# Performance work log

Hardware: AMD Instinct MI355X
Metric: run time of the kernel (lower is better)

Reference implementation:

```python
import jax, jax.numpy as jnp
from jax import lax
import numpy as np

D_MODEL = 1024
BATCH = 32
SEQ = 256
DEPTH = 2
DEC_BATCH = 8
DEC_SEQ = 4096
PAST_LEN = 512

GRID_W = 64
D_A = 512
CONV_A = 31
D_B = 512
CONV_B = 3
N_HEADS = 8
HEAD_DIM = 64
D_C = N_HEADS * HEAD_DIM
WIN_ROWS = 8
WIN_COLS = 16
Q_BLOCK_COLS = 16
K_BLOCK_COLS = 32
N_COL_BLOCKS = GRID_W // Q_BLOCK_COLS
D_FF = 2816
N_MOD = 9
N_IN = 2 * D_A + 3 * D_B + 3 * D_C + 3 * D_MODEL
CTX_Q_BLOCK = 128
EPS = 1e-6
NEG_INF = -1e30


def _rms(x, g):
    xf = x.astype(jnp.float32)
    y = xf * lax.rsqrt(jnp.mean(jnp.square(xf), axis=-1, keepdims=True) + EPS)
    return (y * g.astype(jnp.float32)).astype(x.dtype)


def _layer_norm(x, g, b):
    xf = x.astype(jnp.float32)
    mu = jnp.mean(xf, axis=-1, keepdims=True)
    xc = xf - mu
    y = xc * lax.rsqrt(jnp.mean(jnp.square(xc), axis=-1, keepdims=True) + EPS)
    return (y * g.astype(jnp.float32) + b.astype(jnp.float32)).astype(x.dtype)


def _swiglu(u, w_gate, w_up, w_down):
    return (jax.nn.silu(u @ w_gate) * (u @ w_up)) @ w_down


def _modulation(cvec, w_ada, b_ada):
    m = (jax.nn.silu(cvec) @ w_ada + b_ada).reshape(cvec.shape[0], N_MOD, D_MODEL)
    return [m[:, i][:, None, :] for i in range(N_MOD)]


def _dwconv(x, w, b=None):
    k = w.shape[0]
    y = lax.conv_general_dilated(
        x, w[:, None, :].astype(x.dtype), window_strides=(1,),
        padding=[(k // 2, k // 2)], dimension_numbers=('NWC', 'WIO', 'NWC'),
        feature_group_count=x.shape[-1])
    return y if b is None else y + b


def _project(u, w_in):
    sizes = [D_A, D_A, D_B, D_B, D_B, D_C, D_C, D_C, D_MODEL, D_MODEL]
    idx = [int(i) for i in np.cumsum(sizes)]
    return jnp.split(u @ w_in, idx, axis=-1)


def _heads(t):
    return t.reshape(*t.shape[:-1], N_HEADS, HEAD_DIM)


def _context_attention(q, k, v):
    b, t = q.shape[:2]
    scale = HEAD_DIM ** -0.5
    qb = q.reshape(b, t // CTX_Q_BLOCK, CTX_Q_BLOCK, N_HEADS, HEAD_DIM).transpose(1, 0, 2, 3, 4)

    def block(qi):
        s = jnp.einsum('bqhd,bkhd->bhqk', qi, k).astype(jnp.float32) * scale
        p = jax.nn.softmax(s, axis=-1).astype(v.dtype)
        return jnp.einsum('bhqk,bkhd->bqhd', p, v)

    o = lax.map(block, qb)
    return o.transpose(1, 0, 2, 3, 4).reshape(b, t, D_C)


def _neighbourhood_attention(q, k, v, k_ctx, v_ctx, rpb):
    b, t = q.shape[:2]
    rows = t // GRID_W
    kr = min(WIN_ROWS, rows)
    n_loc = kr * K_BLOCK_COLS
    scale = HEAD_DIM ** -0.5
    qg = q.reshape(b, rows, N_COL_BLOCKS, Q_BLOCK_COLS, N_HEADS, HEAD_DIM)
    kg = k.reshape(b, rows, GRID_W, N_HEADS, HEAD_DIM)
    vg = v.reshape(b, rows, GRID_W, N_HEADS, HEAD_DIM)
    q_cols = np.arange(GRID_W).reshape(N_COL_BLOCKS, Q_BLOCK_COLS)
    win_start = np.clip(q_cols - WIN_COLS // 2, 0, GRID_W - WIN_COLS)
    blk_start = np.clip(np.arange(N_COL_BLOCKS) * Q_BLOCK_COLS - WIN_COLS // 2, 0, GRID_W - K_BLOCK_COLS)
    k_cols = blk_start[:, None] + np.arange(K_BLOCK_COLS)
    kc = k_cols[:, None, :]
    col_valid = (kc >= win_start[..., None]) & (kc < win_start[..., None] + WIN_COLS)
    mask = jnp.asarray(np.broadcast_to(col_valid[:, :, None, :],
                                       (N_COL_BLOCKS, Q_BLOCK_COLS, kr, K_BLOCK_COLS))
                       .reshape(N_COL_BLOCKS, Q_BLOCK_COLS, n_loc))
    dc = np.clip(kc - q_cols[..., None], -(WIN_COLS - 1), WIN_COLS - 1) + WIN_COLS - 1
    col_bias = rpb[:, :, dc]

    def row(r):
        rs = jnp.clip(r - kr // 2, 0, rows - kr)
        k_rows = lax.dynamic_slice_in_dim(kg, rs, kr, axis=1)
        v_rows = lax.dynamic_slice_in_dim(vg, rs, kr, axis=1)
        k_loc = jnp.take(k_rows, k_cols, axis=2).transpose(0, 2, 1, 3, 4, 5).reshape(
            b, N_COL_BLOCKS, n_loc, N_HEADS, HEAD_DIM)
        v_loc = jnp.take(v_rows, k_cols, axis=2).transpose(0, 2, 1, 3, 4, 5).reshape(
            b, N_COL_BLOCKS, n_loc, N_HEADS, HEAD_DIM)
        dr = rs + jnp.arange(kr) - r + WIN_ROWS - 1
        bias = jnp.take(col_bias, dr, axis=1).transpose(0, 2, 3, 1, 4).reshape(
            N_HEADS, N_COL_BLOCKS, Q_BLOCK_COLS, n_loc)
        qr = lax.dynamic_index_in_dim(qg, r, axis=1, keepdims=False)
        s_loc = jnp.einsum('bjqhd,bjkhd->bhjqk', qr, k_loc).astype(jnp.float32) * scale \
            + bias.astype(jnp.float32)
        s_loc = jnp.where(mask, s_loc, NEG_INF)
        s_ctx = jnp.einsum('bjqhd,bphd->bhjqp', qr, k_ctx).astype(jnp.float32) * scale
        p = jax.nn.softmax(jnp.concatenate([s_loc, s_ctx], axis=-1), axis=-1).astype(v.dtype)
        o = jnp.einsum('bhjqk,bjkhd->bjqhd', p[..., :n_loc], v_loc) \
            + jnp.einsum('bhjqp,bphd->bjqhd', p[..., n_loc:], v_ctx)
        return o.reshape(b, GRID_W, N_HEADS, HEAD_DIM)

    o = lax.map(row, jnp.arange(rows))
    return o.transpose(1, 0, 2, 3, 4).reshape(b, t, D_C)


def _layer(x, mods, p, ctx_kv):
    sh1, sc1, g1, sh2, sc2, g2, sh3, sc3, g3 = mods
    u = _rms(x, p['g_ff1']) * (1 + sc1) + sh1
    x = x + 0.5 * g1 * _swiglu(u, p['w_ff1_gate'], p['w_ff1_up'], p['w_ff1_down'])

    u = _rms(x, p['g_mix']) * (1 + sc2) + sh2
    a_val, a_gate, b_g, c_g, h_b, q, k, v, ga, gb, gc = _project(u, p['w_in'])
    ha = _dwconv(a_val * jax.nn.sigmoid(a_gate), p['conv_a_w'], p['conv_a_b'])
    ya = jax.nn.silu(_layer_norm(ha, p['ln_a_g'], p['ln_a_b'])) @ p['w_a_out']
    yb = (b_g * _dwconv(c_g * h_b, p['conv_b_w'])) @ p['w_b_out']
    q = _rms(_heads(q), p['q_norm_g'])
    k = _rms(_heads(k), p['k_norm_g'])
    v = _heads(v)
    if ctx_kv is None:
        o = _context_attention(q, k, v)
        new_kv = (k, v)
    else:
        o = _neighbourhood_attention(q, k, v, ctx_kv[0], ctx_kv[1], p['rpb'])
        new_kv = None
    yc = o @ p['w_c_out']
    m = jax.nn.sigmoid(ga) * ya + jax.nn.sigmoid(gb) * yb + jax.nn.sigmoid(gc) * yc
    x = x + g2 * (m @ p['w_merge'])

    u = _rms(x, p['g_ff2']) * (1 + sc3) + sh3
    x = x + 0.5 * g3 * _swiglu(u, p['w_ff2_gate'], p['w_ff2_up'], p['w_ff2_down'])
    return x, new_kv


def setup_inputs(seed: int = 0) -> dict:
    key = jax.random.key(seed)
    ks = jax.random.split(key, 32)
    f32 = jnp.float32

    def nrm(k, shape, scale):
        return jax.random.normal(k, shape, f32) * scale

    L, D = DEPTH, D_MODEL
    return {
        "x_prompt": nrm(ks[0], (BATCH, SEQ, D), 1.0),
        "x_sample": nrm(ks[1], (DEC_BATCH, DEC_SEQ, D), 1.0),
        "cache_k": nrm(ks[2], (DEC_BATCH, DEPTH, PAST_LEN, N_HEADS, HEAD_DIM), 1.0),
        "cache_v": nrm(ks[3], (DEC_BATCH, DEPTH, PAST_LEN, N_HEADS, HEAD_DIM), 1.0),
        "c": nrm(ks[4], (DEC_BATCH, D), 1.0),
        "c_ctx": nrm(ks[5], (D,), 1.0),
        "w_ada": nrm(ks[6], (L, D, N_MOD * D), 0.5 * D ** -0.5),
        "b_ada": nrm(ks[7], (L, N_MOD * D), 0.02),
        "g_ff1": 1.0 + nrm(ks[8], (L, D), 0.02),
        "w_ff1_gate": nrm(ks[9], (L, D, D_FF), D ** -0.5),
        "w_ff1_up": nrm(ks[10], (L, D, D_FF), D ** -0.5),
        "w_ff1_down": nrm(ks[11], (L, D_FF, D), D_FF ** -0.5),
        "g_mix": 1.0 + nrm(ks[12], (L, D), 0.02),
        "w_in": nrm(ks[13], (L, D, N_IN), D ** -0.5),
        "conv_a_w": nrm(ks[14], (L, CONV_A, D_A), CONV_A ** -0.5),
        "conv_a_b": nrm(ks[15], (L, D_A), 0.02),
        "ln_a_g": 1.0 + nrm(ks[16], (L, D_A), 0.02),
        "ln_a_b": nrm(ks[17], (L, D_A), 0.02),
        "w_a_out": nrm(ks[18], (L, D_A, D), D_A ** -0.5),
        "conv_b_w": nrm(ks[19], (L, CONV_B, D_B), CONV_B ** -0.5),
        "w_b_out": nrm(ks[20], (L, D_B, D), D_B ** -0.5),
        "q_norm_g": 1.0 + nrm(ks[21], (L, HEAD_DIM), 0.02),
        "k_norm_g": 1.0 + nrm(ks[22], (L, HEAD_DIM), 0.02),
        "rpb": nrm(ks[23], (L, N_HEADS, 2 * WIN_ROWS - 1, 2 * WIN_COLS - 1), 0.1),
        "w_c_out": nrm(ks[24], (L, D_C, D), D_C ** -0.5),
        "w_merge": nrm(ks[25], (L, D, D), D ** -0.5),
        "g_ff2": 1.0 + nrm(ks[26], (L, D), 0.02),
        "w_ff2_gate": nrm(ks[27], (L, D, D_FF), D ** -0.5),
        "w_ff2_up": nrm(ks[28], (L, D, D_FF), D ** -0.5),
        "w_ff2_down": nrm(ks[29], (L, D_FF, D), D_FF ** -0.5),
    }


def reference(x_prompt, x_sample, cache_k, cache_v, c, c_ctx, w_ada, b_ada,
              g_ff1, w_ff1_gate, w_ff1_up, w_ff1_down, g_mix, w_in,
              conv_a_w, conv_a_b, ln_a_g, ln_a_b, w_a_out, conv_b_w, w_b_out,
              q_norm_g, k_norm_g, rpb, w_c_out, w_merge,
              g_ff2, w_ff2_gate, w_ff2_up, w_ff2_down):
    h_ctx = x_prompt
    h_lat = x_sample
    new_ks = []
    new_vs = []
    for l in range(DEPTH):
        p = {
            'g_ff1': g_ff1[l], 'w_ff1_gate': w_ff1_gate[l], 'w_ff1_up': w_ff1_up[l],
            'w_ff1_down': w_ff1_down[l], 'g_mix': g_mix[l], 'w_in': w_in[l],
            'conv_a_w': conv_a_w[l], 'conv_a_b': conv_a_b[l], 'ln_a_g': ln_a_g[l],
            'ln_a_b': ln_a_b[l], 'w_a_out': w_a_out[l], 'conv_b_w': conv_b_w[l],
            'w_b_out': w_b_out[l], 'q_norm_g': q_norm_g[l], 'k_norm_g': k_norm_g[l],
            'rpb': rpb[l], 'w_c_out': w_c_out[l], 'w_merge': w_merge[l],
            'g_ff2': g_ff2[l], 'w_ff2_gate': w_ff2_gate[l], 'w_ff2_up': w_ff2_up[l],
            'w_ff2_down': w_ff2_down[l],
        }
        mods_ctx = _modulation(c_ctx[None, :], w_ada[l], b_ada[l])
        mods_lat = _modulation(c, w_ada[l], b_ada[l])
        h_ctx, kv = _layer(h_ctx, mods_ctx, p, None)
        new_ks.append(kv[0])
        new_vs.append(kv[1])
        h_lat, _ = _layer(h_lat, mods_lat, p, (cache_k[:, l], cache_v[:, l]))
    new_k = jnp.stack(new_ks, axis=1)
    new_v = jnp.stack(new_vs, axis=1)
    return (h_ctx, h_lat, new_k, new_v)
```

## Files before the change

### kernel.hip

```cpp
#include <hip/hip_runtime.h>
#include <hip/hip_cooperative_groups.h>
#include <cstdio>
#include <cstdint>
namespace cg = cooperative_groups;

#define LAS __attribute__((address_space(3)))
typedef unsigned short bf16_t;
typedef short bf16x8 __attribute__((ext_vector_type(8)));
typedef short s16x4 __attribute__((ext_vector_type(4)));
typedef float f32x4 __attribute__((ext_vector_type(4)));
typedef unsigned u32x4 __attribute__((ext_vector_type(4)));
typedef unsigned u32x2 __attribute__((ext_vector_type(2)));

constexpr int DM = 1024, NCTX = 8192, NLAT = 32768, MTOK = NCTX + NLAT;
constexpr int DFF = 2816, NIN = 7168, NMODV = 9, MODW = 9 * 1024;
constexpr int NWAVES = 8, NTHR = 512;
constexpr float EPS = 1e-6f;

constexpr size_t MiB = 1u << 20;
constexpr size_t WS_MODS = 1 * MiB;
constexpr size_t WS_W = 2 * MiB;
constexpr size_t W_GU1 = WS_W, W_D1 = W_GU1 + 11 * MiB, W_IN = W_D1 + 11 * MiB / 2, W_B = W_IN + 14 * MiB, W_C = W_B + MiB, W_A = W_C + MiB,
                 W_M = W_A + MiB, W_GU2 = W_M + 2 * MiB, W_D2 = W_GU2 + 11 * MiB;
constexpr size_t WS_U = 54 * MiB, WS_H = 134 * MiB;
constexpr size_t WS_BG = 134 * MiB, WS_Q = 174 * MiB, WS_AOUT = 214 * MiB, WS_GLU = 254 * MiB, WS_CH = 294 * MiB, WS_K = 334 * MiB, WS_V = 374 * MiB;
constexpr size_t WS_GS = 254 * MiB;
constexpr size_t GS_STRIDE = 80 * MiB / 2, BR_STRIDE = 40 * MiB / 2, WO_STRIDE = MiB / 2;
constexpr size_t WS_CK = 494 * MiB, WS_CV = 502 * MiB, WS_END = 510 * MiB;
static_assert(W_D2 + 11 * MiB / 2 <= WS_U, "weights fit");
constexpr int LDS_BYTES = 147456;

__device__ __forceinline__ unsigned f2bf(float f) { unsigned u = __builtin_bit_cast(unsigned, f); return (u + 0x7fffu + ((u >> 16) & 1u)) >> 16; }
__device__ __forceinline__ unsigned pk2(float lo, float hi) { return f2bf(lo) | (f2bf(hi) << 16); }
typedef float f32x2_t __attribute__((ext_vector_type(2))); typedef __bf16 bf16x2_t __attribute__((ext_vector_type(2)));
__device__ __forceinline__ unsigned cvt_pk_bf16(float lo, float hi) { f32x2_t v = {lo, hi}; bf16x2_t b = __builtin_convertvector(v, bf16x2_t); return __builtin_bit_cast(unsigned, b); }
__device__ __forceinline__ float bflo(unsigned w) { return __uint_as_float(w << 16); }
__device__ __forceinline__ float bfhi(unsigned w) { return __uint_as_float(w & 0xffff0000u); }
__device__ __forceinline__ float sigmoidf_(float x) { return __builtin_amdgcn_rcpf(1.f + __expf(-x)); }
__device__ __forceinline__ float siluf_(float x) { return x * sigmoidf_(x); }
__device__ __forceinline__ float wave_sum(float v) {
#pragma unroll
    for (int o = 1; o < 64; o <<= 1) v += __shfl_xor(v, o);
    return v;
}
__device__ __forceinline__ int opaque_zero() { int z; asm volatile("s_mov_b32 %0, 0" : "=s"(z)); return z; }
__device__ __forceinline__ int opaque_vzero() { int z; asm volatile("v_mov_b32 %0, 0" : "=v"(z)); return z; }
template <class T> __device__ __forceinline__ T* launder_ptr(T* p) { T* r; asm volatile("s_mov_b64 %0, %1" : "=s"(r) : "s"(p)); return r; }
#define LDS_WAIT() asm volatile("s_waitcnt lgkmcnt(0)" ::: "memory")

namespace pg8 {
#define PG8_LAS __attribute__((address_space(3)))
constexpr int BM = 256, BK = 64, HALF = 128, HTB = HALF * BK * 2, STAGE_BYTES = 8 * HTB, NXCD = 8, WGM = 8;
__device__ __forceinline__ int lds_byte(int r, int c) { const int st = (r >> 4) * 2 + (c >> 5), rr = r & 15, cc = c & 31, ob = rr * 64 + cc * 2; return st * 1024 + (ob ^ (((ob >> 9) & 1) << 5)); }
__device__ __forceinline__ void stage_rc(int b, int& R, int& C) { const int st = b / 1024, sb = b % 1024, swz = sb ^ (((sb >> 9) & 1) << 5); R = (st >> 1) * 16 + swz / 64; C = (st & 1) * 32 + (swz % 64) / 2; }
__device__ __forceinline__ int perm32(int rho) { const int n = rho >> 4, i = rho & 15; return 8 * (i >> 2) + 4 * n + (i & 3); }

struct Unit { int pm, pn, seg; };
struct Gemm { const bf16_t* A; const bf16_t* Bt; size_t segA, segB; int M, N, K; };

struct Order {
    int nM, nN, nwg, G, c, nseg;
    __device__ void init(int M, int N, int G_, int c_, int nseg_) { nM = M / BM; nN = N / BM; nwg = nM * nN; G = G_; c = c_; nseg = nseg_; }
    __device__ bool next(int i, Unit& u) const {
        const int tile = i / nseg, seg = i - tile * nseg;
        const long L = (long)tile * G + c; if (L >= nwg) return false;
        int wgid = (int)L; { const int q = nwg / NXCD, r = nwg % NXCD, xcd = wgid % NXCD, off = wgid / NXCD; wgid = (xcd < r ? xcd * (q + 1) : r * (q + 1) + (xcd - r) * q) + off; }
        const int nig = WGM * nN, gid = wgid / nig, fm = gid * WGM, gsz = (nM - fm) < WGM ? (nM - fm) : WGM;
        u.pm = fm + ((wgid % nig) % gsz); u.pn = (wgid % nig) / gsz; u.seg = seg; return true;
    }
};

template <class Epi, bool ALIGN_EPI, bool SP2>
__device__ __forceinline__ void gemm_phase(PG8_LAS unsigned char* lds, const Gemm g, const Order& S, const Epi& E) {
    const int tid = threadIdx.x + opaque_vzero(), wid = __builtin_amdgcn_readfirstlane(tid >> 6), lane = tid & 63, wr = wid >> 2, wc = wid & 3, fr = lane & 15, fq = lane >> 4;
    const int K = g.K, nt = K / BK;
    unsigned voffA[2], voffB[2];
#pragma unroll
    for (int i = 0; i < 2; ++i) { int R, C; stage_rc(tid * 16 + i * 8192, R, C); const int Rb = Epi::PERM ? ((R & ~31) + perm32(R & 31)) : R;
        voffA[i] = (unsigned)(R * K + C) * 2u; voffB[i] = (unsigned)(Rb * K + C) * 2u; }
    const size_t kstep = (size_t)(BK * 2);
    const size_t hstep = (size_t)HALF * K * 2;
    const size_t tstep = 2 * hstep;
    const unsigned ldsw = (unsigned)wid * 1024u;
    const int aoff = lds_byte(wr * 64 + fr, fq * 8), boff = lds_byte(wc * 32 + fr, fq * 8);
#define PG8_SA(b, h) (((b) * 2 + (h)) * HTB)
#define PG8_SB(b, h) ((4 + (b) * 2 + (h)) * HTB)
#define PG8_STAGE(bufoff, gbase, voff) do { _Pragma("unroll") for (int _i = 0; _i < 2; ++_i) \
        __builtin_amdgcn_global_load_lds((const unsigned*)((const char*)(gbase) + (voff)[_i]), (PG8_LAS unsigned*)(lds + (bufoff) + ldsw + _i * 8192), 16, 0, 0); } while (0)
#define PG8_LDA(dst, b, h) do { _Pragma("unroll") for (int m = 0; m < 4; ++m) _Pragma("unroll") for (int k = 0; k < 2; ++k) dst[m][k] = *(const PG8_LAS bf16x8*)(lds + PG8_SA(b, h) + aoff + m * 2048 + k * 1024); } while (0)
#define PG8_LDB(dst, b, h) do { _Pragma("unroll") for (int n = 0; n < 2; ++n) _Pragma("unroll") for (int k = 0; k < 2; ++k) dst[n][k] = *(const PG8_LAS bf16x8*)(lds + PG8_SB(b, h) + boff + n * 2048 + k * 1024); } while (0)
#define PG8_MMA(ai, bj, At, Bt) do { __builtin_amdgcn_s_setprio(1); _Pragma("unroll") for (int m = 0; m < 4; ++m) _Pragma("unroll") for (int n = 0; n < 2; ++n) _Pragma("unroll") for (int k = 0; k < 2; ++k) \
        acc[ai][bj][m][n] = __builtin_amdgcn_mfma_f32_16x16x32_bf16(Bt[n][k], At[m][k], acc[ai][bj][m][n], 0, 0, 0); __builtin_amdgcn_s_setprio(0); } while (0)
#define PG8_WAIT_V(n) asm volatile("s_waitcnt vmcnt(" #n ")" ::: "memory")
#define PG8_WAIT_L(n) asm volatile("s_waitcnt lgkmcnt(" #n ")" ::: "memory")
#define PG8_BAR __builtin_amdgcn_s_barrier()
#define PG8_SCHED __builtin_amdgcn_sched_barrier(0)
    Unit cur, nxt; int ui = 0;
    if (!S.next(0, cur)) return;
    f32x4 acc[2][2][4][2];
#pragma unroll
    for (int a = 0; a < 2; ++a)
#pragma unroll
        for (int b = 0; b < 2; ++b)
#pragma unroll
            for (int m = 0; m < 4; ++m)
#pragma unroll
                for (int n = 0; n < 2; ++n) acc[a][b][m][n] = (f32x4){0.f, 0.f, 0.f, 0.f};
    bf16x8 At[4][2], B0[2][2], B1[2][2];
    const char* cA = (const char*)(g.A + cur.seg * g.segA) + (size_t)cur.pm * tstep; const char* cB = (const char*)(g.Bt + cur.seg * g.segB) + (size_t)cur.pn * tstep;
    if constexpr (SP2) {
        PG8_STAGE(PG8_SB(0, 0), cB, voffB); PG8_STAGE(PG8_SB(0, 1), cB + hstep, voffB); PG8_STAGE(PG8_SA(0, 0), cA, voffA); PG8_STAGE(PG8_SA(0, 1), cA + hstep, voffA);
        if (wr == 1) PG8_BAR;
        PG8_WAIT_V(2); PG8_BAR;
        PG8_STAGE(PG8_SB(1, 0), cB + kstep, voffB); PG8_STAGE(PG8_SA(1, 0), cA + kstep, voffA); PG8_STAGE(PG8_SB(1, 1), cB + hstep + kstep, voffB);
        PG8_WAIT_V(6); PG8_BAR;
    } else {
        PG8_STAGE(PG8_SB(0, 0), cB, voffB); PG8_STAGE(PG8_SA(0, 0), cA, voffA); PG8_STAGE(PG8_SB(0, 1), cB + hstep, voffB); PG8_STAGE(PG8_SA(0, 1), cA + hstep, voffA);
        if (wr == 1) PG8_BAR;
        PG8_WAIT_V(4); PG8_BAR;
        PG8_STAGE(PG8_SB(1, 0), cB + kstep, voffB); PG8_STAGE(PG8_SA(1, 0), cA + kstep, voffA); PG8_STAGE(PG8_SB(1, 1), cB + hstep + kstep, voffB);
        PG8_WAIT_V(6); PG8_BAR;
    }
    for (;;) {
        const bool has_next = S.next(ui + 1, nxt);
        const char* nA = has_next ? (const char*)(g.A + nxt.seg * g.segA) + (size_t)nxt.pm * tstep : cA; const char* nB = has_next ? (const char*)(g.Bt + nxt.seg * g.segB) + (size_t)nxt.pn * tstep : cB;
        for (int t = 0; t < nt; t += 2) {
            const bool last = (t == nt - 2);
            const char* a1 = cA + (size_t)(t + 1) * kstep;
            const char* a2 = last ? nA : cA + (size_t)(t + 2) * kstep; const char* b2 = last ? nB : cB + (size_t)(t + 2) * kstep;
            const char* a3 = a2 + kstep; const char* b3 = b2 + kstep;
            if constexpr (SP2) {
            PG8_LDB(B0, 0, 0); PG8_LDB(B1, 0, 1); PG8_SCHED; PG8_LDA(At, 0, 0); PG8_STAGE(PG8_SA(1, 1), a1 + hstep, voffA);
            PG8_WAIT_V(8); PG8_WAIT_L(0); PG8_BAR; PG8_MMA(0, 0, At, B0); PG8_MMA(0, 1, At, B1); PG8_BAR; PG8_SCHED;
            PG8_LDA(At, 0, 1); PG8_STAGE(PG8_SB(0, 0), b2, voffB); PG8_STAGE(PG8_SB(0, 1), b2 + hstep, voffB); PG8_STAGE(PG8_SA(0, 0), a2, voffA);
            PG8_WAIT_V(8); PG8_WAIT_L(0); PG8_BAR; PG8_MMA(1, 0, At, B0); PG8_MMA(1, 1, At, B1); PG8_BAR; PG8_SCHED;
            PG8_LDB(B0, 1, 0); PG8_LDB(B1, 1, 1); PG8_SCHED; PG8_LDA(At, 1, 0); PG8_STAGE(PG8_SA(0, 1), a2 + hstep, voffA);
            PG8_WAIT_V(8); PG8_WAIT_L(0); PG8_BAR; PG8_MMA(0, 0, At, B0); PG8_MMA(0, 1, At, B1); PG8_BAR; PG8_SCHED;
            PG8_LDA(At, 1, 1); PG8_STAGE(PG8_SB(1, 0), b3, voffB); PG8_STAGE(PG8_SB(1, 1), b3 + hstep, voffB); PG8_STAGE(PG8_SA(1, 0), a3, voffA);
            PG8_WAIT_V(8); PG8_WAIT_L(0); PG8_BAR; PG8_MMA(1, 0, At, B0); PG8_MMA(1, 1, At, B1); PG8_BAR; PG8_SCHED;
            } else {
            PG8_LDB(B0, 0, 0); PG8_SCHED; PG8_LDA(At, 0, 0); PG8_STAGE(PG8_SA(1, 1), a1 + hstep, voffA);
            PG8_WAIT_L(8); PG8_BAR; PG8_WAIT_L(0); PG8_MMA(0, 0, At, B0); PG8_BAR; PG8_SCHED;
            PG8_LDB(B1, 0, 1); PG8_STAGE(PG8_SB(0, 0), b2, voffB);
            PG8_BAR; PG8_WAIT_L(0); PG8_MMA(0, 1, At, B1); PG8_BAR;
            PG8_LDA(At, 0, 1); PG8_STAGE(PG8_SA(0, 0), a2, voffA);
            PG8_BAR; PG8_WAIT_L(0); PG8_MMA(1, 0, At, B0); PG8_BAR; PG8_SCHED;
            PG8_STAGE(PG8_SB(0, 1), b2 + hstep, voffB);
            PG8_WAIT_V(6); PG8_BAR; PG8_MMA(1, 1, At, B1); PG8_BAR;
            PG8_LDB(B0, 1, 0); PG8_SCHED; PG8_LDA(At, 1, 0); PG8_STAGE(PG8_SA(0, 1), a2 + hstep, voffA);
            PG8_WAIT_L(8); PG8_BAR; PG8_WAIT_L(0); PG8_MMA(0, 0, At, B0); PG8_BAR; PG8_SCHED;
// ... 244 lines not shown
}
__device__ __forceinline__ int win_dst(int n) {
    if (n < 512) return 256 * (n >> 7) + (n & 127);
    if (n < 1024) { const int s = n - 512; return 256 * (s >> 7) + 128 + (s & 127); }
    if (n < 1536) return 2048 + (n - 1024);
    if (n < 2048) { const int s = n - 1536; return 1024 + 256 * (s >> 7) + (s & 127); }
    if (n < 2560) { const int s = n - 2048; return 1024 + 256 * (s >> 7) + 128 + (s & 127); }
    if (n < 3584) { const int base = n < 3072 ? 2560 : 3072; const int s = n - base, head = s >> 6, dim = s & 63;
        return base + 256 * (head >> 2) + 128 * (dim >> 5) + 32 * (head & 3) + (dim & 31); }
    return n;
}
__device__ __forceinline__ void convert_weights(const Args& a, int l, unsigned char* lds, int gw, int ngw, int wave, int lane) {
    float* scr = (float*)(lds + wave * 8448);
    unsigned char* ws = (unsigned char*)inp(a, 31);
    constexpr int I_GU = 16 * 88, I_D = 44 * 32, I_IN = 16 * 224, I_O = 8 * 32, I_M = 16 * 32;
    constexpr int NIT = 6 * I_GU + I_IN + 3 * I_O + I_M;
    static_assert(I_GU == I_D, "");
    for (int it = gw; it < NIT; it += ngw) {
        int r = it;
        if (r < 6 * I_GU) {
            const int which = r / I_GU; r -= which * I_GU;
            const int ff = which / 3, kind = which % 3;
            if (kind < 2) {
                const float* W = inp(a, (ff ? 27 : 9) + kind) + (size_t)l * DM * DFF;
                const int kb = r / 88, nb = r % 88, n0 = nb * 32;
                cvt_block(W, DFF, DM, kb * 64, n0, (bf16_t*)(ws + (ff ? W_GU2 : W_GU1)), 256 * (n0 >> 7) + 128 * kind + (n0 & 127), scr, lane);
            } else {
                const float* W = inp(a, ff ? 29 : 11) + (size_t)l * DFF * DM;
                const int kb = r / 32, nb = r % 32;
                cvt_block(W, DM, DFF, kb * 64, nb * 32, (bf16_t*)(ws + (ff ? W_D2 : W_D1)), nb * 32, scr, lane);
            }
            continue;
        }
        r -= 6 * I_GU;
        if (r < I_IN) { const int kb = r / 224, nb = r % 224; cvt_block(inp(a, 13) + (size_t)l * DM * NIN, NIN, DM, kb * 64, nb * 32, (bf16_t*)(ws + W_IN), win_dst(nb * 32), scr, lane); continue; }
        r -= I_IN;
        if (r < 3 * I_O) { const int which = r / I_O; r -= which * I_O; const int kb = r / 32, nb = r % 32;
            const float* W = inp(a, which == 0 ? 18 : (which == 1 ? 20 : 24)) + (size_t)l * 512 * DM;
            cvt_block(W, DM, 512, kb * 64, nb * 32, (bf16_t*)(ws + (which == 0 ? W_A : (which == 1 ? W_B : W_C))), nb * 32, scr, lane); continue; }
        r -= 3 * I_O;
        { const int kb = r / 32, nb = r % 32; cvt_block(inp(a, 25) + (size_t)l * DM * DM, DM, DM, kb * 64, nb * 32, (bf16_t*)(ws + W_M), nb * 32, scr, lane); }
    }
}

__device__ __forceinline__ void compute_mods(const Args& a, unsigned char* lds, int tid, int wave, int lane) {
    float* sT = (float*)lds;
    float* red = (float*)(lds + 49152);
    const float* c = inp(a, 4); const float* cctx = inp(a, 5);
    for (int k = tid; k < DM; k += NTHR) {
        sT[k * 12 + 0] = siluf_(cctx[k]);
#pragma unroll
        for (int v = 1; v < 9; ++v) sT[k * 12 + v] = siluf_(c[(v - 1) * DM + k]);
        sT[k * 12 + 9] = 0.f; sT[k * 12 + 10] = 0.f; sT[k * 12 + 11] = 0.f;
    }
    __syncthreads();
    float* mods = (float*)((unsigned char*)inp(a, 31) + WS_MODS);
    for (int unit = blockIdx.x; unit < 288; unit += gridDim.x) {
        const int l = unit / 144, cb = unit % 144, col = cb * 64 + lane;
        const float* W = inp(a, 6) + (size_t)l * DM * MODW + col;
        float acc[9];
#pragma unroll
        for (int v = 0; v < 9; ++v) acc[v] = 0.f;
#pragma unroll 32
        for (int kk = 0; kk < 128; ++kk) {
            const int k = wave * 128 + kk;
            const float w = W[(size_t)k * MODW];
            const f32x4 s0 = *(const f32x4*)(sT + k * 12), s1 = *(const f32x4*)(sT + k * 12 + 4), s2 = *(const f32x4*)(sT + k * 12 + 8);
            acc[0] += s0[0] * w; acc[1] += s0[1] * w; acc[2] += s0[2] * w; acc[3] += s0[3] * w;
            acc[4] += s1[0] * w; acc[5] += s1[1] * w; acc[6] += s1[2] * w; acc[7] += s1[3] * w; acc[8] += s2[0] * w;
        }
#pragma unroll
        for (int v = 0; v < 9; ++v) red[(wave * 9 + v) * 64 + lane] = acc[v];
        __syncthreads();
        for (int idx = tid; idx < 576; idx += NTHR) {
            const int v = idx >> 6, ln = idx & 63; float s = inp(a, 7)[(size_t)l * MODW + cb * 64 + ln];
#pragma unroll
            for (int w = 0; w < 8; ++w) s += red[(w * 9 + v) * 64 + ln];
            mods[((size_t)l * 9 + v) * MODW + cb * 64 + ln] = s;
        }
        __syncthreads();
    }
}

__device__ __forceinline__ void adaln_phase(const float* in0, const float* in1, const float* g, const float* modl, int ish, bf16_t* U, int gw, int ngw, int lane) {
    static_assert(MTOK % (2 * 256 * NWAVES) == 0, "row pairs");
    for (int row0 = gw; row0 < MTOK; row0 += 2 * ngw) {
        f32x4 x[2][4];
#pragma unroll
        for (int h = 0; h < 2; ++h) { const int row = min(row0 + h * ngw, MTOK - 1); const float* xr = (row < NCTX ? in0 : in1) + (size_t)row * DM;
#pragma unroll
            for (int j = 0; j < 4; ++j) x[h][j] = *(const f32x4*)(xr + 256 * j + 4 * lane); }
#pragma unroll
        for (int h = 0; h < 2; ++h) {
            const int row = row0 + h * ngw; if (row >= MTOK) break;
            const int v = row < NCTX ? 0 : 1 + ((row - NCTX) >> 12);
            const float* sh = modl + (size_t)v * MODW + ish * DM; const float* sc = sh + DM;
            float ss = 0.f;
#pragma unroll
            for (int j = 0; j < 4; ++j) ss += (x[h][j][0] * x[h][j][0] + x[h][j][1] * x[h][j][1]) + (x[h][j][2] * x[h][j][2] + x[h][j][3] * x[h][j][3]);
            const float rinv = __builtin_amdgcn_rsqf(wave_sum(ss) * (1.f / DM) + EPS);
#pragma unroll
            for (int j = 0; j < 4; ++j) {
                const int c = 256 * j + 4 * lane;
                const f32x4 gg = *(const f32x4*)(g + c), s1 = *(const f32x4*)(sc + c), s0 = *(const f32x4*)(sh + c);
                const f32x4 y = x[h][j] * rinv * gg * (s1 + 1.f) + s0;
                u32x2 w; w.x = pk2(y[0], y[1]); w.y = pk2(y[2], y[3]);
                *(u32x2*)(U + (size_t)row * DM + c) = w;
            }
        }
    }
}

namespace att {
constexpr int TK = 128, PITCH = 144, KS_OFF = 0, VS_OFF = TK * PITCH, RPB_OFF = 2 * TK * PITCH, CNT_OFF = RPB_OFF + 15 * 32 * 4, HALF_BYTES = 39936;
static_assert(CNT_OFF + 64 <= HALF_BYTES, "attention LDS map");
typedef short v4i16_t __attribute__((ext_vector_type(4)));
__device__ __forceinline__ s16x4 vtr(const LAS char* p) { return __builtin_bit_cast(s16x4, __builtin_amdgcn_ds_read_tr16_b64_v4i16((LAS v4i16_t*)p)); }

struct TileSrc { const bf16_t* k; const bf16_t* v; };

template <bool LOCAL>
__device__ __forceinline__ void tile_compute(const LAS char* ldsb, const bf16x8 (&qf)[2], f32x4 (&O)[4], float& mrun, float& lrun,
                                             int hl, int kbase, int koff, int fr, int fq, int lane, const float* rpbrow, const int (&dci)[8], unsigned vmask) {
    constexpr int NMT = LOCAL ? 2 : 4;
#define ATT_KEYOFF(mt) (kbase + (LOCAL ? koff : 0) + 16 * (mt))
    f32x4 s[NMT];
#pragma unroll
    for (int mt = 0; mt < NMT; ++mt) {
        s[mt] = (f32x4){0.f, 0.f, 0.f, 0.f};
#pragma unroll
        for (int ks = 0; ks < 2; ++ks) {
            const bf16x8 kf = *(const LAS bf16x8*)(ldsb + KS_OFF + (ATT_KEYOFF(mt) + fr) * PITCH + hl * 128 + ks * 64 + fq * 16);
            s[mt] = __builtin_amdgcn_mfma_f32_16x16x32_bf16(kf, qf[ks], s[mt], 0, 0, 0);
        }
    }
    constexpr float C1 = 0.125f * 1.4426950408889634f;
    float tmax = -1e30f;
    if (LOCAL) {
#pragma unroll
        for (int mt = 0; mt < NMT; ++mt)
#pragma unroll
            for (int j = 0; j < 4; ++j) {
                float v = __builtin_fmaf(s[mt][j], C1, rpbrow[dci[mt * 4 + j]]);
                if (!((vmask >> (mt * 4 + j)) & 1u)) v = -1e30f;
                s[mt][j] = v; tmax = fmaxf(tmax, v);
            }
    } else {
#pragma unroll
        for (int mt = 0; mt < NMT; ++mt)
#pragma unroll
            for (int j = 0; j < 4; ++j) tmax = fmaxf(tmax, s[mt][j]);
        tmax *= C1;
    }
    tmax = fmaxf(tmax, __shfl_xor(tmax, 16)); tmax = fmaxf(tmax, __shfl_xor(tmax, 32));
    const float mnew = fmaxf(mrun, tmax), alpha = __builtin_amdgcn_exp2f(mrun - mnew);
    float psum = 0.f;
#pragma unroll
    for (int mt = 0; mt < NMT; ++mt)
#pragma unroll
        for (int j = 0; j < 4; ++j) { const float p = __builtin_amdgcn_exp2f(LOCAL ? s[mt][j] - mnew : __builtin_fmaf(s[mt][j], C1, -mnew)); s[mt][j] = p; psum += p; }
    lrun = lrun * alpha + psum; mrun = mnew;
#pragma unroll
    for (int dt = 0; dt < 4; ++dt) O[dt] = O[dt] * alpha;
    const int g = lane >> 4, q = (lane & 15) >> 2, p4 = lane & 3;
#pragma unroll
    for (int kk = 0; kk < NMT / 2; ++kk) {
        bf16x8 pb;
        { const u32x4 w = pg8::pack8(s[2 * kk], s[2 * kk + 1]); pb = __builtin_bit_cast(bf16x8, w); }
#pragma unroll
        for (int dt = 0; dt < 4; ++dt) {
            const LAS char* vb = ldsb + VS_OFF + hl * 128 + 32 * dt + 8 * p4;
            const s16x4 v0 = vtr(vb + (ATT_KEYOFF(2 * kk) + 4 * g + q) * PITCH);
            const s16x4 v1 = vtr(vb + (ATT_KEYOFF(2 * kk + 1) + 4 * g + q) * PITCH);
            bf16x8 vf; vf[0] = v0[0]; vf[1] = v0[1]; vf[2] = v0[2]; vf[3] = v0[3]; vf[4] = v1[0]; vf[5] = v1[1]; vf[6] = v1[2]; vf[7] = v1[3];
            O[dt] = __builtin_amdgcn_mfma_f32_16x16x32_bf16(vf, pb, O[dt], 0, 0, 0);
        }
    }
// ... 145 lines not shown
        const bf16_t* cp = CH + (size_t)row * 512 + ch * 8; bf16_t* bp = BG + (size_t)row * 512 + ch * 8;
        const u32x4 c1 = *(const u32x4*)cp, c2 = *(const u32x4*)(cp + 512);
        const u32x4 c0 = pos > 0 ? *(const u32x4*)(cp - 512) : z;
        const u32x4 c3 = pos + 2 < len ? *(const u32x4*)(cp + 1024) : z;
        const u32x4 b0 = *(const u32x4*)bp, b1 = *(const u32x4*)(bp + 512);
        f32x4 wa[3], wb[3];
#pragma unroll
        for (int j = 0; j < 3; ++j) { wa[j] = *(const f32x4*)(w3 + j * 512 + ch * 8); wb[j] = *(const f32x4*)(w3 + j * 512 + ch * 8 + 4); }
        const f32x4 y0a = cb_lo(b0) * (cb_lo(c0) * wa[0] + cb_lo(c1) * wa[1] + cb_lo(c2) * wa[2]), y0b = cb_hi(b0) * (cb_hi(c0) * wb[0] + cb_hi(c1) * wb[1] + cb_hi(c2) * wb[2]);
        const f32x4 y1a = cb_lo(b1) * (cb_lo(c1) * wa[0] + cb_lo(c2) * wa[1] + cb_lo(c3) * wa[2]), y1b = cb_hi(b1) * (cb_hi(c1) * wb[0] + cb_hi(c2) * wb[1] + cb_hi(c3) * wb[2]);
        *(u32x4*)bp = pg8::pack8(y0a, y0b); *(u32x4*)(bp + 512) = pg8::pack8(y1a, y1b);
    }
}

#define XB_TMO      128
#define XB_XCNT(j)  (256  + 64 * (j))
#define XB_XSUB(j)  (1280 + 64 * (j))
#define XB_XGEN(j)  (2304 + 64 * (j))
#define XB_TOP      3328
#define XB_TOPGEN   3392
#define XCD_BAR_WORDS 3456
#define XB_SPIN_CAP (1u << 18)

__device__ __forceinline__ unsigned xb_ld(unsigned* p)              { return __hip_atomic_load(p, __ATOMIC_RELAXED, __HIP_MEMORY_SCOPE_AGENT); }
__device__ __forceinline__ unsigned xb_add(unsigned* p, unsigned v) { return __hip_atomic_fetch_add(p, v, __ATOMIC_RELAXED, __HIP_MEMORY_SCOPE_AGENT); }
__device__ __forceinline__ unsigned xb_xcc_id() { return (unsigned)__builtin_amdgcn_s_getreg((3 << 11) | 20) & 0xFu; }
#define XB_SPIN(cond, bar) do { unsigned _sp = 0; while (cond) { __builtin_amdgcn_s_sleep(1); \
    if ((++_sp & 255u) == 0u) { if (xb_ld(&(bar)[XB_TMO])) break; if (_sp > XB_SPIN_CAP) { atomicAdd(&(bar)[XB_TMO], 1u); break; } } } } while (0)

struct XcdBarrier {
    unsigned* bar; unsigned x;
    volatile LAS unsigned* st;
};

__device__ __forceinline__ XcdBarrier xcd_barrier_post(unsigned* bar, volatile LAS unsigned* st) {
    XcdBarrier b; b.bar = bar; b.x = xb_xcc_id(); b.st = st;
    if (threadIdx.x == 0) (void)xb_add(&bar[XB_XCNT(b.x)], 1u);
    return b;
}
__device__ __forceinline__ void xcd_barrier_complete(unsigned* bar, unsigned x, unsigned& nloc, unsigned& nx) {
    const unsigned G = gridDim.x * gridDim.y * gridDim.z;
    unsigned sum, cnt, mine, sp = 0u;
    for (;;) {
        sum = 0u; cnt = 0u; mine = 0u;
#pragma unroll
        for (unsigned j = 0; j < 16; ++j) { const unsigned c = xb_ld(&bar[XB_XCNT(j)]); sum += c; cnt += (c > 0u) ? 1u : 0u; mine = (j == x) ? c : mine; }
        if (sum == G) break;
        __builtin_amdgcn_s_sleep(1);
        if ((++sp & 255u) == 0u) { if (xb_ld(&bar[XB_TMO])) break; if (sp > XB_SPIN_CAP) { atomicAdd(&bar[XB_TMO], 1u); break; } }
    }
    nloc = mine > 0u ? mine : 1u; nx = cnt > 0u ? cnt : 1u;
}

__device__ __forceinline__ void xcd_barrier(const XcdBarrier& b) {
    asm volatile("s_waitcnt vmcnt(0)" ::: "memory");
    __syncthreads();
    if (threadIdx.x == 0) {
        unsigned* bar = b.bar;
        __builtin_amdgcn_s_waitcnt(0);
        unsigned nloc = b.st[0], nx = b.st[1];
        if (nloc == 0u) { xcd_barrier_complete(bar, b.x, nloc, nx); b.st[0] = nloc; b.st[1] = nx; }
        const unsigned old = xb_add(&bar[XB_XSUB(b.x)], 1u);
        const unsigned gen = old / nloc;
        if (old + 1u == (gen + 1u) * nloc) {
            __builtin_amdgcn_fence(__ATOMIC_RELEASE, "agent");
            asm volatile("s_waitcnt vmcnt(0)" ::: "memory");
            const unsigned og = xb_add(&bar[XB_TOP], 1u);
            const unsigned tg = og / nx;
            if (og + 1u == (tg + 1u) * nx) xb_add(&bar[XB_TOPGEN], 1u);
            else XB_SPIN(xb_ld(&bar[XB_TOPGEN]) == tg, bar);
            __builtin_amdgcn_fence(__ATOMIC_ACQUIRE, "agent");
            xb_add(&bar[XB_XGEN(b.x)], 1u);
            asm volatile("s_waitcnt vmcnt(0)" ::: "memory");
        } else {
            XB_SPIN(xb_ld(&bar[XB_XGEN(b.x)]) == gen, bar);
            __builtin_amdgcn_fence(__ATOMIC_ACQUIRE, "agent");
            asm volatile("s_waitcnt vmcnt(0)" ::: "memory");
        }
    }
    __syncthreads();
}


#ifndef PHASE_MASK
#define PHASE_MASK 0xFFFFF
#endif
#define PH_ON(n) ((PHASE_MASK >> (n)) & 1)
#ifndef LAST_PHASE
#define LAST_PHASE 99
#endif
#define PHX(n) if (l * 12 + (n) <= LAST_PHASE)

__global__ void __launch_bounds__(NTHR, 2) fwd_megakernel(Args a) {
    extern __shared__ __attribute__((aligned(16))) unsigned char lds[];
    cg::grid_group grid = cg::this_grid();
    const int G = gridDim.x, bx = blockIdx.x;
    PG8_LAS unsigned char* ldsg = (PG8_LAS unsigned char*)lds;
    grid.sync();
    volatile LAS unsigned* bst = (volatile LAS unsigned*)((LAS unsigned char*)lds + LDS_BYTES - 64);
    if (threadIdx.x < 16) bst[threadIdx.x] = 0u;
    __syncthreads();
    (void)xcd_barrier_post((unsigned*)inp(a, 31), bst);
#define GSYNC() do { XcdBarrier b_; b_.bar = (unsigned*)inp(a, 31); b_.x = xb_xcc_id(); b_.st = (volatile LAS unsigned*)((LAS unsigned char*)lds + LDS_BYTES - 64); xcd_barrier(b_); } while (0)
#define TIDS const int tid = threadIdx.x + opaque_vzero(), lane = tid & 63, wave = __builtin_amdgcn_readfirstlane(tid >> 6); \
             const int gw = bx * NWAVES + wave, ngw = G * NWAVES, gtid = bx * NTHR + tid, nthreads = G * NTHR; (void)gw; (void)ngw; (void)gtid; (void)nthreads; (void)lane;
#define BASES const int z_ = opaque_zero(); unsigned char* ws = (unsigned char*)inp(a, 31); float* out = (float*)inp(a, 30); const int lp = l + z_; const int bxp = bx + z_, Gp = G + z_; (void)bxp; (void)Gp; \
              const float* modl = (const float*)(ws + WS_MODS) + (size_t)lp * 9 * MODW; (void)modl; (void)out;

    {
        TIDS
#if PH_ON(0)
        compute_mods(a, lds, tid, wave, lane);
#endif
        unsigned char* ws = (unsigned char*)inp(a, 31);
        bf16_t* CK = (bf16_t*)(ws + WS_CK); bf16_t* CV = (bf16_t*)(ws + WS_CV);
        for (int i = gtid; i < 2 * 524288; i += nthreads) {
            const int which = i >= 524288; const int j = which ? i - 524288 : i;
            const float* src = inp(a, which ? 3 : 2) + (size_t)j * 8; bf16_t* dst = (which ? CV : CK) + (size_t)j * 8;
            const f32x4 x0 = *(const f32x4*)src, x1 = *(const f32x4*)(src + 4);
            u32x4 w; w.x = pk2(x0[0], x0[1]); w.y = pk2(x0[2], x0[3]); w.z = pk2(x1[0], x1[1]); w.w = pk2(x1[2], x1[3]);
            *(u32x4*)dst = w;
        }
    }
    GSYNC();

    for (int l = 0; l < 2; ++l) {
        PHX(1) {
            TIDS BASES
#if PH_ON(1)
            convert_weights(a, lp, lds, gw, ngw, wave, lane);
#endif
#if PH_ON(2)
            const float* xin0 = lp == 0 ? inp(a, 0) : out;
            const float* xin1 = lp == 0 ? inp(a, 1) - (size_t)NCTX * DM : out;
            adaln_phase(xin0, xin1, inp(a, 8) + lp * DM, modl, 0, (bf16_t*)(ws + WS_U), gw, ngw, lane);
#endif
        }
        GSYNC();
#if PH_ON(3)
        PHX(2) { BASES
          pg8::Gemm g{(const bf16_t*)(ws + WS_U), (const bf16_t*)(ws + W_GU1), 0, 0, MTOK, 2 * DFF, DM}; pg8::Order S; S.init(MTOK, 2 * DFF, Gp, bxp, 1);
          pg8::EpiSwiGLU E{(bf16_t*)(ws + WS_H)}; pg8::gemm_phase<pg8::EpiSwiGLU, true, true>(ldsg, g, S, E); }
#endif
        GSYNC();
#if PH_ON(4)
        PHX(3) { BASES
          const float* xin0 = lp == 0 ? inp(a, 0) : out;
          const float* xin1 = lp == 0 ? inp(a, 1) - (size_t)NCTX * DM : out;
          pg8::Gemm g{(const bf16_t*)(ws + WS_H), (const bf16_t*)(ws + W_D1), 0, 0, MTOK, DM, DFF}; pg8::Order S; S.init(MTOK, DM, Gp, bxp, 1);
          pg8::EpiResid E{xin0, xin1, out, modl + 2 * DM, 0.5f}; pg8::gemm_phase<pg8::EpiResid, true, true>(ldsg, g, S, E); }
#endif
        GSYNC();
#if PH_ON(14)
        PHX(4) { TIDS BASES
          adaln_phase(out, out, inp(a, 12) + lp * DM, modl, 3, (bf16_t*)(ws + WS_U), gw, ngw, lane); }
#endif
        GSYNC();
#if PH_ON(5)
        PHX(5) { BASES
          float* newk = out + (size_t)MTOK * DM; float* newv = newk + (size_t)32 * 2 * 256 * 512;
          pg8::Gemm g{(const bf16_t*)(ws + WS_U), (const bf16_t*)(ws + W_IN), 0, 0, MTOK, 4096, DM}; pg8::Order S; S.init(MTOK, 4096, Gp, bxp, 1);
          pg8::EpiWin E{(bf16_t*)(ws + WS_GLU), (bf16_t*)(ws + WS_CH), (bf16_t*)(ws + WS_BG), (bf16_t*)(ws + WS_Q), (bf16_t*)(ws + WS_K), (bf16_t*)(ws + WS_V),
                        inp(a, 21) + lp * 64, inp(a, 22) + lp * 64, newk, newv, lp};
          pg8::gemm_phase<pg8::EpiWin, true, true>(ldsg, g, S, E); }
#endif
        GSYNC();
        PHX(6) {
            TIDS BASES
            bf16_t* Q = (bf16_t*)(ws + WS_Q); const bf16_t* Kb = (const bf16_t*)(ws + WS_K); const bf16_t* Vb = (const bf16_t*)(ws + WS_V);
#if PH_ON(11)
            {
            const bf16_t* CK = (const bf16_t*)(ws + WS_CK); const bf16_t* CV = (const bf16_t*)(ws + WS_CV);
            const float* rpb_l = inp(a, 23) + (size_t)lp * 8 * 15 * 31;
            {
                const int half = wave >> 2, ht = tid & 255, J = wave & 3;
                unsigned char* hlds = lds + half * att::HALF_BYTES;
                if (ht == 0) *(volatile LAS unsigned*)(LAS unsigned char*)(hlds + att::CNT_OFF) = 0u;
                __syncthreads();
                unsigned btarget = 0u;
                const int hw = bxp * 2 + half, nhw = Gp * 2;
                for (int u = hw; u < 4096; u += nhw) {
                    const int b = u >> 9, head = (u >> 6) & 7, r = u & 63;
                    const size_t co = (size_t)((b * 2 + lp) * 512) * 512;
                    att::unit<true>(hlds, btarget, Q, Kb, Vb, CK + co, CV + co, rpb_l, NCTX + b * 4096 + r * 64, NCTX + b * 4096, head, r, ht, J, lane);
                }
                for (int u = hw; u < 1024; u += nhw) {
                    const int b = u >> 5, head = (u >> 2) & 7, qb = u & 3;
                    att::unit<false>(hlds, btarget, Q, Kb, Vb, nullptr, nullptr, nullptr, b * 256 + qb * 64, b * 256, head, 0, ht, J, lane);
                }
                __syncthreads();
            }
            }
#endif
#if PH_ON(12)
            {
            const float* cw = inp(a, 14) + (size_t)lp * 31 * 512; const float* cb = inp(a, 15) + lp * 512; const float* lg = inp(a, 16) + lp * 512; const float* lb = inp(a, 17) + lp * 512;
            for (int u = bxp; u < 1280; u += Gp) {
                int rowbase, len, t0;
                if (u < 256) { rowbase = (u >> 3) * 256; len = 256; t0 = (u & 7) * 32; }
                else { const int v = u - 256; rowbase = NCTX + (v >> 7) * 4096; len = 4096; t0 = (v & 127) * 32; }
                conva_unit(lds, (const bf16_t*)(ws + WS_GLU), (bf16_t*)(ws + WS_AOUT), cw, cb, lg, lb, rowbase, len, t0, tid, wave, lane);
            }
            }
#endif
#if PH_ON(13)
            convb_phase((bf16_t*)(ws + WS_BG), (const bf16_t*)(ws + WS_CH), inp(a, 19) + (size_t)lp * 3 * 512, gtid, nthreads);
#endif
        }
        GSYNC();
#if PH_ON(6)
        PHX(7) { BASES
          const bf16_t* Wg = (const bf16_t*)(ws + W_IN) + (size_t)4096 * DM;
          pg8::Gemm g{(const bf16_t*)(ws + WS_U), Wg, 0, 0, MTOK, 3072, DM}; pg8::Order S; S.init(MTOK, 3072, Gp, bxp, 1);
          pg8::EpiGates E{(bf16_t*)(ws + WS_GS)}; pg8::gemm_phase<pg8::EpiGates, true, true>(ldsg, g, S, E); }
#endif
        GSYNC();
#if PH_ON(7)
        PHX(8) { BASES
          pg8::Gemm g{(const bf16_t*)(ws + WS_BG), (const bf16_t*)(ws + W_B), BR_STRIDE, WO_STRIDE, MTOK, DM, 512}; pg8::Order S; S.init(MTOK, DM, Gp, bxp, 3);
          pg8::EpiM E{(const bf16_t*)(ws + WS_GS), (bf16_t*)(ws + WS_U)}; pg8::gemm_phase<pg8::EpiM, true, true>(ldsg, g, S, E); }
#endif
        GSYNC();
#if PH_ON(8)
        PHX(9) { BASES
          pg8::Gemm g{(const bf16_t*)(ws + WS_U), (const bf16_t*)(ws + W_M), 0, 0, MTOK, DM, DM}; pg8::Order S; S.init(MTOK, DM, Gp, bxp, 1);
          pg8::EpiResid E{out, out, out, modl + 5 * DM, 1.0f}; pg8::gemm_phase<pg8::EpiResid, true, true>(ldsg, g, S, E); }
#endif
        GSYNC();
#if PH_ON(14)
        PHX(10) { TIDS BASES
          adaln_phase(out, out, inp(a, 26) + lp * DM, modl, 6, (bf16_t*)(ws + WS_U), gw, ngw, lane); }
#endif
        GSYNC();
#if PH_ON(9)
        PHX(11) { BASES
          pg8::Gemm g{(const bf16_t*)(ws + WS_U), (const bf16_t*)(ws + W_GU2), 0, 0, MTOK, 2 * DFF, DM}; pg8::Order S; S.init(MTOK, 2 * DFF, Gp, bxp, 1);
          pg8::EpiSwiGLU E{(bf16_t*)(ws + WS_H)}; pg8::gemm_phase<pg8::EpiSwiGLU, true, true>(ldsg, g, S, E); }
#endif
        GSYNC();
#if PH_ON(10)
        PHX(12) { BASES
          pg8::Gemm g{(const bf16_t*)(ws + WS_H), (const bf16_t*)(ws + W_D2), 0, 0, MTOK, DM, DFF}; pg8::Order S; S.init(MTOK, DM, Gp, bxp, 1);
          pg8::EpiResid E{out, out, out, modl + 8 * DM, 0.5f}; pg8::gemm_phase<pg8::EpiResid, true, true>(ldsg, g, S, E); }
#endif
        if (l == 0) GSYNC();
    }
}

extern "C" void kernel_launch(void* const* d_in, const int* in_sizes, int n_in, void* d_out, int out_size, void* d_ws, size_t ws_size, hipStream_t stream) {
    static int grid = 0;
    if (grid == 0) {
        if (n_in != 30 || ws_size < WS_END) { fprintf(stderr, "kernel_launch: unexpected inputs (n_in %d, ws %zu)\n", n_in, ws_size); grid = -1; return; }
        int dev = 0, cus = 0, per_cu = 0;
        hipGetDevice(&dev);
        hipDeviceGetAttribute(&cus, hipDeviceAttributeMultiprocessorCount, dev);
        hipFuncSetAttribute((const void*)fwd_megakernel, hipFuncAttributeMaxDynamicSharedMemorySize, LDS_BYTES);
        hipOccupancyMaxActiveBlocksPerMultiprocessor(&per_cu, (const void*)fwd_megakernel, NTHR, LDS_BYTES);
        if (per_cu < 1) per_cu = 1;
        (void)hipGetLastError();
        grid = cus;
        if (grid > 256) grid = 256;
    }
    if (grid < 0) return;
    Args a{};
    for (int i = 0; i < 30; ++i) a.in[i] = (const float*)d_in[i];
    a.in[30] = (const float*)d_out; a.in[31] = (const float*)d_ws;
    (void)hipMemsetAsync(d_ws, 0, 16384, stream);
    void* args[] = {&a};
    hipError_t e = hipLaunchCooperativeKernel((const void*)fwd_megakernel, dim3(grid), dim3(NTHR), args, LDS_BYTES, stream);
    if (e != hipSuccess) fprintf(stderr, "cooperative launch failed: %s (grid %d)\n", hipGetErrorString(e), grid);
}
```

Baseline: 5.594 ms.

## Overlap tail GEMM wave with early adaLN rows via counter handoff

The down-projection GEMMs that feed the next adaLN now run in two passes. When the last tile wave only fills half the workgroups, that wave is remapped onto the final rows, and a counter signals once the first rows are finished. The idle half of the workgroups waits on the counter and computes adaLN for the early rows, and the later adaLN phase then covers only the remaining rows. This fills the partial last wave with useful work, at the cost of extra atomics and spin-waiting, plus a tile remapping that only applies when the grid size satisfies the divisibility conditions.

```diff
diff --git a/kernel.hip b/kernel.hip
--- a/kernel.hip
+++ b/kernel.hip
@@ -59,13 +59,19 @@
 struct Gemm { const bf16_t* A; const bf16_t* Bt; size_t segA, segB; int M, N, K; };
 
 struct Order {
-    int nM, nN, nwg, G, c, nseg;
-    __device__ void init(int M, int N, int G_, int c_, int nseg_) { nM = M / BM; nN = N / BM; nwg = nM * nN; G = G_; c = c_; nseg = nseg_; }
+    int nM, nN, nwg, G, c, nseg, tail, nMf, i0, imax;
+    __device__ void init(int M, int N, int G_, int c_, int nseg_) { nM = M / BM; nN = N / BM; nwg = nM * nN; G = G_; c = c_; nseg = nseg_; tail = 0; nMf = nM; i0 = 0; imax = 1 << 30; }
+    __device__ void window(int i0_, int imax_, int want_tail) {
+        if (want_tail && nseg == 1 && (nwg % G) * 2 == G && ((G / 2) % nN) == 0) { tail = 1; nMf = nM - (G / 2) / nN; }
+        i0 = i0_; imax = imax_; }
     __device__ bool next(int i, Unit& u) const {
+        i += i0; if (i >= imax) return false;
         const int tile = i / nseg, seg = i - tile * nseg;
-        const long L = (long)tile * G + c; if (L >= nwg) return false;
-        int wgid = (int)L; { const int q = nwg / NXCD, r = nwg % NXCD, xcd = wgid % NXCD, off = wgid / NXCD; wgid = (xcd < r ? xcd * (q + 1) : r * (q + 1) + (xcd - r) * q) + off; }
-        const int nig = WGM * nN, gid = wgid / nig, fm = gid * WGM, gsz = (nM - fm) < WGM ? (nM - fm) : WGM;
+        const int nwf = nMf * nN;
+        if (tail && tile == nwf / G) { if (c >= G / 2) return false; u.pm = nMf + c / nN; u.pn = c % nN; u.seg = 0; return true; }
+        const long L = (long)tile * G + c; if (L >= nwf) return false;
+        int wgid = (int)L; { const int q = nwf / NXCD, r = nwf % NXCD, xcd = wgid % NXCD, off = wgid / NXCD; wgid = (xcd < r ? xcd * (q + 1) : r * (q + 1) + (xcd - r) * q) + off; }
+        const int nig = WGM * nN, gid = wgid / nig, fm = gid * WGM, gsz = (nMf - fm) < WGM ? (nMf - fm) : WGM;
         u.pm = fm + ((wgid % nig) % gsz); u.pn = (wgid % nig) / gsz; u.seg = seg; return true;
     }
 };
@@ -476,17 +482,17 @@
     }
 }
 
-__device__ __forceinline__ void adaln_phase(const float* in0, const float* in1, const float* g, const float* modl, int ish, bf16_t* U, int gw, int ngw, int lane) {
+__device__ __forceinline__ void adaln_phase(const float* in0, const float* in1, const float* g, const float* modl, int ish, bf16_t* U, int rb, int re, int gw, int ngw, int lane) {
     static_assert(MTOK % (2 * 256 * NWAVES) == 0, "row pairs");
-    for (int row0 = gw; row0 < MTOK; row0 += 2 * ngw) {
+    for (int row0 = rb + gw; row0 < re; row0 += 2 * ngw) {
         f32x4 x[2][4];
 #pragma unroll
-        for (int h = 0; h < 2; ++h) { const int row = min(row0 + h * ngw, MTOK - 1); const float* xr = (row < NCTX ? in0 : in1) + (size_t)row * DM;
+        for (int h = 0; h < 2; ++h) { const int row = min(row0 + h * ngw, re - 1); const float* xr = (row < NCTX ? in0 : in1) + (size_t)row * DM;
 #pragma unroll
             for (int j = 0; j < 4; ++j) x[h][j] = *(const f32x4*)(xr + 256 * j + 4 * lane); }
 #pragma unroll
         for (int h = 0; h < 2; ++h) {
-            const int row = row0 + h * ngw; if (row >= MTOK) break;
+            const int row = row0 + h * ngw; if (row >= re) break;
             const int v = row < NCTX ? 0 : 1 + ((row - NCTX) >> 12);
             const float* sh = modl + (size_t)v * MODW + ish * DM; const float* sc = sh + DM;
             float ss = 0.f;
@@ -798,6 +804,20 @@
 }
 
 
+constexpr int EARLY_ROWS = 128 * 256;
+__device__ __forceinline__ bool tail_ok(int G) { return ((MTOK / 256 * 4) % G) * 2 == G && ((G / 2) % 4) == 0 && (MTOK / 256 - (G / 2) / 4) * 256 == EARLY_ROWS; }
+__device__ __forceinline__ void handoff_signal(unsigned* ctr) {
+    asm volatile("s_waitcnt vmcnt(0)" ::: "memory"); __syncthreads();
+    if (threadIdx.x == 0) { __builtin_amdgcn_fence(__ATOMIC_RELEASE, "agent"); asm volatile("s_waitcnt vmcnt(0)" ::: "memory");
+        (void)__hip_atomic_fetch_add(ctr, 1u, __ATOMIC_RELAXED, __HIP_MEMORY_SCOPE_AGENT); }
+}
+__device__ __forceinline__ void handoff_wait(unsigned* ctr, unsigned want) {
+    if (threadIdx.x == 0) { unsigned sp = 0;
+        while (__hip_atomic_load(ctr, __ATOMIC_RELAXED, __HIP_MEMORY_SCOPE_AGENT) < want && ++sp < (1u << 22)) __builtin_amdgcn_s_sleep(8);
+        __builtin_amdgcn_fence(__ATOMIC_ACQUIRE, "agent"); asm volatile("s_waitcnt vmcnt(0)" ::: "memory"); }
+    __syncthreads();
+}
+
 #ifndef PHASE_MASK
 #define PHASE_MASK 0xFFFFF
 #endif
@@ -849,7 +869,7 @@
 #if PH_ON(2)
             const float* xin0 = lp == 0 ? inp(a, 0) : out;
             const float* xin1 = lp == 0 ? inp(a, 1) - (size_t)NCTX * DM : out;
-            adaln_phase(xin0, xin1, inp(a, 8) + lp * DM, modl, 0, (bf16_t*)(ws + WS_U), gw, ngw, lane);
+            adaln_phase(xin0, xin1, inp(a, 8) + lp * DM, modl, 0, (bf16_t*)(ws + WS_U), (lp != 0 && tail_ok(Gp)) ? EARLY_ROWS : 0, MTOK, gw, ngw, lane);
 #endif
         }
         GSYNC();
@@ -864,12 +884,24 @@
           const float* xin0 = lp == 0 ? inp(a, 0) : out;
           const float* xin1 = lp == 0 ? inp(a, 1) - (size_t)NCTX * DM : out;
           pg8::Gemm g{(const bf16_t*)(ws + WS_H), (const bf16_t*)(ws + W_D1), 0, 0, MTOK, DM, DFF}; pg8::Order S; S.init(MTOK, DM, Gp, bxp, 1);
-          pg8::EpiResid E{xin0, xin1, out, modl + 2 * DM, 0.5f}; pg8::gemm_phase<pg8::EpiResid, true, true>(ldsg, g, S, E); }
+          pg8::EpiResid E{xin0, xin1, out, modl + 2 * DM, 0.5f};
+          unsigned* hctr = (unsigned*)ws + 3600 + 64 * (lp * 2);
+#pragma nounroll
+          for (int pass = 0; pass < 2; ++pass) {
+              S.window(pass * 2, pass ? (1 << 30) : 2, 1);
+              pg8::gemm_phase<pg8::EpiResid, true, true>(ldsg, g, S, E);
+              if (pass == 0) handoff_signal(hctr);
+          }
+          if (S.tail && bxp >= Gp / 2) {
+              TIDS
+              handoff_wait(hctr, (unsigned)Gp);
+              adaln_phase(out, out, inp(a, 12) + lp * DM, modl, 3, (bf16_t*)(ws + WS_U), 0, EARLY_ROWS, (bxp - Gp / 2) * NWAVES + wave, (Gp / 2) * NWAVES, lane);
+          } }
 #endif
         GSYNC();
 #if PH_ON(14)
         PHX(4) { TIDS BASES
-          adaln_phase(out, out, inp(a, 12) + lp * DM, modl, 3, (bf16_t*)(ws + WS_U), gw, ngw, lane); }
+          adaln_phase(out, out, inp(a, 12) + lp * DM, modl, 3, (bf16_t*)(ws + WS_U), tail_ok(Gp) ? EARLY_ROWS : 0, MTOK, gw, ngw, lane); }
 #endif
         GSYNC();
 #if PH_ON(5)
@@ -945,7 +977,7 @@
         GSYNC();
 #if PH_ON(14)
         PHX(10) { TIDS BASES
-          adaln_phase(out, out, inp(a, 26) + lp * DM, modl, 6, (bf16_t*)(ws + WS_U), gw, ngw, lane); }
+          adaln_phase(out, out, inp(a, 26) + lp * DM, modl, 6, (bf16_t*)(ws + WS_U), 0, MTOK, gw, ngw, lane); }
 #endif
         GSYNC();
 #if PH_ON(9)
@@ -957,7 +989,20 @@
 #if PH_ON(10)
         PHX(12) { BASES
           pg8::Gemm g{(const bf16_t*)(ws + WS_H), (const bf16_t*)(ws + W_D2), 0, 0, MTOK, DM, DFF}; pg8::Order S; S.init(MTOK, DM, Gp, bxp, 1);
-          pg8::EpiResid E{out, out, out, modl + 8 * DM, 0.5f}; pg8::gemm_phase<pg8::EpiResid, true, true>(ldsg, g, S, E); }
+          pg8::EpiResid E{out, out, out, modl + 8 * DM, 0.5f};
+          unsigned* hctr = (unsigned*)ws + 3600 + 64 * (lp * 2 + 1);
+          const int npass = lp == 0 ? 2 : 1;
+#pragma nounroll
+          for (int pass = 0; pass < npass; ++pass) {
+              S.window(pass * 2, (npass == 2 && pass == 0) ? 2 : (1 << 30), npass == 2);
+              pg8::gemm_phase<pg8::EpiResid, true, true>(ldsg, g, S, E);
+              if (npass == 2 && pass == 0) handoff_signal(hctr);
+          }
+          if (npass == 2 && S.tail && bxp >= Gp / 2) {
+              TIDS
+              handoff_wait(hctr, (unsigned)Gp);
+              adaln_phase(out, out, inp(a, 8) + (lp + 1) * DM, modl + 9 * MODW, 0, (bf16_t*)(ws + WS_U), 0, EARLY_ROWS, (bxp - Gp / 2) * NWAVES + wave, (Gp / 2) * NWAVES, lane);
+          } }
 #endif
         if (l == 0) GSYNC();
     }
```

Result: no change. 5.576 ms (-0.3%).
